# Kernel optimization log

Measured on AMD Instinct MI355X. Metric: run time of the kernel, lower is better.

The kernel has to match this reference:

```python
"""Two-layer hybrid streaming encoder trunk, one inference step for two request groups.

Layer i uses token mixer (i mod 2): 0 -> chunked gMLP spatial gating (mixer A), 1 -> stick-breaking
attention (mixer B). Each layer: x + W_out( mixer(RMSNorm(x)) * silu(gate) ), where one combined input
projection per layer produces the mixer inputs and the SiLU gate path. A final RMSNorm is applied.
All mixers are chunk-causal (CHUNK = 64); stick-breaking attention is strictly per-frame causal.

Inputs:
  x_prompt   (BATCH, SEQ, D_MODEL)        first SEQ frames of BATCH new streams (positions 0..SEQ-1)
  x_sample   (DEC_BATCH, DEC_SEQ, D_MODEL) next frames of DEC_BATCH running streams (positions PAST_LEN..)
  cache_sb_k (N_B_LAYERS, DEC_BATCH, PAST_LEN, SB_HEADS, SB_HEAD_DIM) stick-breaking keys of cached frames
  cache_sb_v (N_B_LAYERS, DEC_BATCH, PAST_LEN, SB_HEADS, SB_HEAD_DIM) stick-breaking values of cached frames
  weights (see setup_inputs)
Outputs (tuple):
  y_prompt      (BATCH, SEQ, D_MODEL)
  y_sample      (DEC_BATCH, DEC_SEQ, D_MODEL)
  k_prompt_new  (N_B_LAYERS, BATCH, SEQ, SB_HEADS, SB_HEAD_DIM)      K rows written by the prompt frames
  v_prompt_new  (N_B_LAYERS, BATCH, SEQ, SB_HEADS, SB_HEAD_DIM)      V rows written by the prompt frames
  k_sample_new  (N_B_LAYERS, DEC_BATCH, DEC_SEQ, SB_HEADS, SB_HEAD_DIM) K rows of the new frames
  v_sample_new  (N_B_LAYERS, DEC_BATCH, DEC_SEQ, SB_HEADS, SB_HEAD_DIM) V rows of the new frames
  gm_v_sample   (N_A_LAYERS, DEC_BATCH, DEC_SEQ, GM_WIDTH)  normalised gMLP v rows of the open 128-block
"""
import jax, jax.numpy as jnp
from jax import lax

D_MODEL = 2048
BATCH = 4
SEQ = 2048
DEPTH = 2
DEC_BATCH = 8
DEC_SEQ = 32
PAST_LEN = 1024

CHUNK = 64
N_MIXERS = 2
N_A_LAYERS = (DEPTH + 1) // 2
N_B_LAYERS = DEPTH // 2
EXPAND = 2
GM_WIDTH = EXPAND * D_MODEL
GM_BLOCK = 128
GM_GROUPS = 16
GM_GROUP_DIM = GM_WIDTH // GM_GROUPS
SB_HEADS = 16
SB_HEAD_DIM = D_MODEL // SB_HEADS
SB_WIDTH = SB_HEADS * SB_HEAD_DIM
SB_Q_BLOCK = 128
NORM_EPS = 1e-6
LN_EPS = 1e-5


def rms_norm(x, g):
    xf = x.astype(jnp.float32)
    y = xf * lax.rsqrt(jnp.mean(xf * xf, axis=-1, keepdims=True) + NORM_EPS)
    return (y * g.astype(jnp.float32)).astype(x.dtype)


def layer_norm(x, g, b):
    xf = x.astype(jnp.float32)
    mu = jnp.mean(xf, axis=-1, keepdims=True)
    xc = xf - mu
    var = jnp.mean(xc * xc, axis=-1, keepdims=True)
    y = xc * lax.rsqrt(var + LN_EPS) * g.astype(jnp.float32) + b.astype(jnp.float32)
    return y.astype(x.dtype)


def chunk_causal_mask(n):
    pos = jnp.arange(n)
    return (pos[None, :] // CHUNK) <= (pos[:, None] // CHUNK)


def gmlp_branch(h, w_in, ln_g, ln_b, w_s, b_s, w_out):
    """Chunked gMLP spatial gating. h: (B, L, D), L a multiple of GM_BLOCK or L <= GM_BLOCK starting a block.
    Returns (delta (B, L, D), normalised v rows (B, L, GM_WIDTH))."""
    bsz, seq_len, _ = h.shape
    blk = min(seq_len, GM_BLOCK)
    n_blk = seq_len // blk
    proj = jnp.einsum('bld,de->ble', h, w_in)
    u, v, z = jnp.split(proj, 3, axis=-1)
    u = jax.nn.gelu(u)
    v = layer_norm(jax.nn.gelu(v), ln_g, ln_b)
    w = w_s[:, :blk, :blk] * chunk_causal_mask(blk).astype(w_s.dtype)
    vb = v.reshape(bsz, n_blk, blk, GM_GROUPS, GM_GROUP_DIM)
    mixed = jnp.einsum('gts,bnsgc->bntgc', w, vb) + b_s[:, :blk].T[None, None, :, :, None]
    s = u * mixed.reshape(bsz, seq_len, GM_WIDTH)
    y = s * jax.nn.silu(z)
    return jnp.einsum('ble,ed->bld', y, w_out), v


def stick_breaking_attend(q, k, v, q_offset):
    """q: (B, Tq, H, Dh) at positions q_offset..q_offset+Tq-1; k, v: (B, Tk, H, Dh) at positions 0..Tk-1.
    o_t = sum_{s<t} beta_ts prod_{s<j<t} (1 - beta_tj) v_s, beta = sigmoid(q.k / sqrt(Dh))."""
    tq = q.shape[1]
    scale = SB_HEAD_DIM ** -0.5
    outs = []
    for start in range(0, tq, SB_Q_BLOCK):
        stop = min(start + SB_Q_BLOCK, tq)
        n_keys = q_offset + stop
        qb = q[:, start:stop].astype(jnp.float32)
        kb = k[:, :n_keys].astype(jnp.float32)
        vb = v[:, :n_keys].astype(jnp.float32)
        logits = jnp.einsum('bqhd,bkhd->bhqk', qb, kb) * scale
        t_pos = q_offset + jnp.arange(start, stop)
        s_pos = jnp.arange(n_keys)
        strict = s_pos[None, :] < t_pos[:, None]
        log_fail = jnp.where(strict, jax.nn.log_sigmoid(-logits), 0.0)
        later_fail = lax.cumsum(log_fail, axis=3, reverse=True) - log_fail
        weights = jnp.where(strict, jnp.exp(jax.nn.log_sigmoid(logits) + later_fail), 0.0)
        outs.append(jnp.einsum('bhqk,bkhd->bqhd', weights, vb))
    return jnp.concatenate(outs, axis=1).astype(v.dtype)


def sb_branch(h, w_in, w_out, cache_k, cache_v):
    """Stick-breaking attention branch with SiLU gate. cache_k/v: (B, P, H, Dh) or None.
    Returns (delta (B, L, D), new K rows, new V rows)."""
    bsz, seq_len, _ = h.shape
    proj = jnp.einsum('bld,de->ble', h, w_in)
    q, k, v, z = jnp.split(proj, 4, axis=-1)
    q = q.reshape(bsz, seq_len, SB_HEADS, SB_HEAD_DIM)
    k = k.reshape(bsz, seq_len, SB_HEADS, SB_HEAD_DIM)
    v = v.reshape(bsz, seq_len, SB_HEADS, SB_HEAD_DIM)
    if cache_k is None:
        o = stick_breaking_attend(q, k, v, 0)
    else:
        k_all = jnp.concatenate([cache_k.astype(k.dtype), k], axis=1)
        v_all = jnp.concatenate([cache_v.astype(v.dtype), v], axis=1)
        o = stick_breaking_attend(q, k_all, v_all, cache_k.shape[1])
    y = o.reshape(bsz, seq_len, SB_WIDTH) * jax.nn.silu(z)
    return jnp.einsum('ble,ed->bld', y, w_out), k, v


def setup_inputs(seed: int = 0) -> dict:
    key = jax.random.key(seed)
    ks = jax.random.split(key, 16)
    f32 = jnp.float32
    x_prompt = jax.random.normal(ks[0], (BATCH, SEQ, D_MODEL), f32)
    x_sample = jax.random.normal(ks[1], (DEC_BATCH, DEC_SEQ, D_MODEL), f32)
    cache_sb_k = jax.random.normal(ks[2], (N_B_LAYERS, DEC_BATCH, PAST_LEN, SB_HEADS, SB_HEAD_DIM), f32)
    cache_sb_v = jax.random.normal(ks[3], (N_B_LAYERS, DEC_BATCH, PAST_LEN, SB_HEADS, SB_HEAD_DIM), f32)
    norm_g = 1.0 + 0.02 * jax.random.normal(ks[4], (DEPTH, D_MODEL), f32)
    final_norm_g = 1.0 + 0.02 * jax.random.normal(ks[5], (D_MODEL,), f32)
    gm_w_in = jax.random.normal(ks[6], (N_A_LAYERS, D_MODEL, 3 * GM_WIDTH), f32) * D_MODEL ** -0.5
    gm_ln_g = 1.0 + 0.02 * jax.random.normal(ks[7], (N_A_LAYERS, GM_WIDTH), f32)
    gm_ln_b = 0.02 * jax.random.normal(ks[8], (N_A_LAYERS, GM_WIDTH), f32)
    gm_w_s = jax.random.normal(ks[9], (N_A_LAYERS, GM_GROUPS, GM_BLOCK, GM_BLOCK), f32) * GM_BLOCK ** -0.5
    gm_b_s = 1.0 + 0.02 * jax.random.normal(ks[10], (N_A_LAYERS, GM_GROUPS, GM_BLOCK), f32)
    gm_w_out = jax.random.normal(ks[11], (N_A_LAYERS, GM_WIDTH, D_MODEL), f32) * GM_WIDTH ** -0.5
    sb_w_in = jax.random.normal(ks[12], (N_B_LAYERS, D_MODEL, 4 * SB_WIDTH), f32) * D_MODEL ** -0.5
    sb_w_out = jax.random.normal(ks[13], (N_B_LAYERS, SB_WIDTH, D_MODEL), f32) * SB_WIDTH ** -0.5
    return {"x_prompt": x_prompt, "x_sample": x_sample, "cache_sb_k": cache_sb_k, "cache_sb_v": cache_sb_v,
            "norm_g": norm_g, "final_norm_g": final_norm_g,
            "gm_w_in": gm_w_in, "gm_ln_g": gm_ln_g, "gm_ln_b": gm_ln_b, "gm_w_s": gm_w_s, "gm_b_s": gm_b_s,
            "gm_w_out": gm_w_out, "sb_w_in": sb_w_in, "sb_w_out": sb_w_out}


def reference(x_prompt, x_sample, cache_sb_k, cache_sb_v, norm_g, final_norm_g,
              gm_w_in, gm_ln_g, gm_ln_b, gm_w_s, gm_b_s, gm_w_out, sb_w_in, sb_w_out):
    xp, xs = x_prompt, x_sample
    gm_v_rows = []
    kp_rows, vp_rows, ks_rows, vs_rows = [], [], [], []
    for i in range(DEPTH):
        hp = rms_norm(xp, norm_g[i])
        hs = rms_norm(xs, norm_g[i])
        j = i // N_MIXERS
        if i % N_MIXERS == 0:
            dp, _ = gmlp_branch(hp, gm_w_in[j], gm_ln_g[j], gm_ln_b[j], gm_w_s[j], gm_b_s[j], gm_w_out[j])
            ds, v_new = gmlp_branch(hs, gm_w_in[j], gm_ln_g[j], gm_ln_b[j], gm_w_s[j], gm_b_s[j], gm_w_out[j])
            gm_v_rows.append(v_new)
        else:
            dp, kp, vp = sb_branch(hp, sb_w_in[j], sb_w_out[j], None, None)
            ds, kn, vn = sb_branch(hs, sb_w_in[j], sb_w_out[j], cache_sb_k[j], cache_sb_v[j])
            kp_rows.append(kp)
            vp_rows.append(vp)
            ks_rows.append(kn)
            vs_rows.append(vn)
        xp = xp + dp
        xs = xs + ds
    y_prompt = rms_norm(xp, final_norm_g)
    y_sample = rms_norm(xs, final_norm_g)
    k_prompt_new = jnp.stack(kp_rows)
    v_prompt_new = jnp.stack(vp_rows)
    k_sample_new = jnp.stack(ks_rows)
    v_sample_new = jnp.stack(vs_rows)
    gm_v_sample = jnp.stack(gm_v_rows)
    return (y_prompt, y_sample, k_prompt_new, v_prompt_new, k_sample_new, v_sample_new, gm_v_sample)
```

## Files before the change

### kernel.hip

```cpp
#include <hip/hip_runtime.h>
#include <hip/hip_cooperative_groups.h>
#include <cstdio>
#include <cstdint>
namespace cg = cooperative_groups;

#define LAS __attribute__((address_space(3)))
typedef unsigned short bf16_t;
typedef short bf16x8 __attribute__((ext_vector_type(8)));
typedef short s16x4 __attribute__((ext_vector_type(4)));
typedef float f32x4 __attribute__((ext_vector_type(4)));
typedef float f32x2 __attribute__((ext_vector_type(2)));
typedef unsigned u32x4 __attribute__((ext_vector_type(4)));
typedef unsigned u32x2 __attribute__((ext_vector_type(2)));

constexpr int DM = 2048, MP = 8192, MS = 256, MT = MP + MS;
constexpr int GW = 4096, N1 = 3 * GW, N3 = 4 * DM;
constexpr size_t MiB = 1u << 20;
constexpr size_t WS_CTL = 0;
constexpr size_t WS_W1T = 4 * MiB, WS_W2T = 52 * MiB, WS_W3T = 68 * MiB, WS_W4T = 100 * MiB;
constexpr size_t WS_RA = 108 * MiB;
constexpr size_t WS_RB = 141 * MiB;
constexpr size_t WS_LNP = 339 * MiB;
constexpr size_t WS_SS1 = 344 * MiB;
constexpr size_t WS_SS2 = 346 * MiB;
// ... 7 lines not shown
    float* out; unsigned char* ws;
};

__device__ __forceinline__ unsigned cvt_pk_bf16(float lo, float hi) { unsigned r; asm volatile("v_cvt_pk_bf16_f32 %0, %1, %2" : "=v"(r) : "v"(lo), "v"(hi)); return r; }
__device__ __forceinline__ void st_wt16(void* ptr, u32x4 v) { asm volatile("global_store_dwordx4 %0, %1, off sc1\n\ts_nop 1" :: "v"(ptr), "v"(v) : "memory"); }
__device__ __forceinline__ void st_wt8(void* ptr, u32x2 v) { asm volatile("global_store_dwordx2 %0, %1, off sc1" :: "v"(ptr), "v"(v) : "memory"); }
__device__ __forceinline__ void st_wt4(void* ptr, unsigned v) { asm volatile("global_store_dword %0, %1, off sc1" :: "v"(ptr), "v"(v) : "memory"); }
__device__ __forceinline__ float bf_lo(unsigned w) { return __uint_as_float(w << 16); }
__device__ __forceinline__ float bf_hi(unsigned w) { return __uint_as_float(w & 0xffff0000u); }
__device__ __forceinline__ float fast_sigmoid_mul(float x, float arg) { return x * __builtin_amdgcn_rcpf(1.0f + __builtin_amdgcn_exp2f(-1.4426950408889634f * arg)); }
__device__ __forceinline__ float gelu_tanh(float x) { return fast_sigmoid_mul(x, x * (1.5957691216057308f + 0.07135481627260025f * x * x)); }
__device__ __forceinline__ float silu(float x) { return fast_sigmoid_mul(x, x); }
__device__ __forceinline__ f32x2 exp2_2(f32x2 a) { f32x2 r; r.x = __builtin_amdgcn_exp2f(a.x); r.y = __builtin_amdgcn_exp2f(a.y); return r; }
__device__ __forceinline__ f32x2 rcp_2(f32x2 a) { f32x2 r; r.x = __builtin_amdgcn_rcpf(a.x); r.y = __builtin_amdgcn_rcpf(a.y); return r; }
__device__ __forceinline__ f32x2 gelu_den2(f32x2 x) { return exp2_2(x * ((x * x) * (-0.10294324f) + (-2.3022082f))) + 1.0f; }
__device__ __forceinline__ f32x2 silu_den2(f32x2 x) { return exp2_2(x * (-1.4426950408889634f)) + 1.0f; }
__device__ __forceinline__ f32x2 gelu2(f32x2 x) { return x * rcp_2(gelu_den2(x)); }
__device__ __forceinline__ f32x2 silu2(f32x2 x) { return x * rcp_2(silu_den2(x)); }
__device__ __forceinline__ f32x2 guz2(f32x2 u, f32x2 z) { return (u * z) * rcp_2(gelu_den2(u) * silu_den2(z)); }
__device__ __forceinline__ float wave_sum(float v) {
#pragma unroll
    for (int o = 1; o < 64; o <<= 1) v += __shfl_xor(v, o);
    return v;
}

namespace pg8 {
constexpr int BM = 256, BK = 64, HALF = 128, HTB = HALF * BK * 2, STAGE_BYTES = 8 * HTB, NXCD = 8, WGM = 8;
__host__ __device__ __forceinline__ int lds_byte(int r, int c) { const int st = (r >> 4) * 2 + (c >> 5), rr = r & 15, cc = c & 31, ob = rr * 64 + cc * 2; return st * 1024 + (ob ^ (((ob >> 9) & 1) << 5)); }
__host__ __device__ __forceinline__ void stage_rc(int b, int& R, int& C) { const int st = b / 1024, sb = b % 1024, swz = sb ^ (((sb >> 9) & 1) << 5); R = (st >> 1) * 16 + swz / 64; C = (st & 1) * 32 + (swz % 64) / 2; }
__host__ __device__ __forceinline__ int perm32(int rho) { const int n = rho >> 4, i = rho & 15; return 8 * (i >> 2) + 4 * n + (i & 3); }
struct Unit { int pm, pn; };
struct Gemm { const bf16_t* A; const bf16_t* Bt; int M, N, K; };
struct StaticOrder {
    static constexpr bool PUBLISH = false; unsigned* cnt = nullptr;
    int nM, nN, nwg, G, c;
    __host__ __device__ void init(int M, int N, int G_, int c_) { nM = M / BM; nN = N / BM; nwg = nM * nN; G = G_; c = c_; }
    __host__ __device__ bool next(int i, Unit& u) const {
        const long L = (long)i * G + c; if (L >= nwg) return false;
        int wgid = (int)L; { const int q = nwg / NXCD, r = nwg % NXCD, xcd = wgid % NXCD, off = wgid / NXCD; wgid = (xcd < r ? xcd * (q + 1) : r * (q + 1) + (xcd - r) * q) + off; }
        const int nig = WGM * nN, gid = wgid / nig, fm = gid * WGM, gsz = (nM - fm) < WGM ? (nM - fm) : WGM;
        u.pm = fm + ((wgid % nig) % gsz); u.pn = (wgid % nig) / gsz; return true;
    }
    __device__ __forceinline__ void a_ready(const Unit&) const {}
    __device__ __forceinline__ void done(const Unit&) const {}
};
__device__ __forceinline__ void panel_publish(unsigned* cnt, int pm) {
    asm volatile("s_waitcnt vmcnt(0)" ::: "memory");
    __builtin_amdgcn_s_barrier();
    if (threadIdx.x < 64) {
        __builtin_amdgcn_fence(__ATOMIC_RELEASE, "agent");
        asm volatile("s_waitcnt vmcnt(0)" ::: "memory");
        if (threadIdx.x == 0) __hip_atomic_fetch_add(cnt + 64 * pm, 1u, __ATOMIC_RELAXED, __HIP_MEMORY_SCOPE_AGENT);
    }
}
__device__ __forceinline__ void panel_publish_wt(unsigned* cnt, int pm) {
    asm volatile("s_waitcnt vmcnt(0)" ::: "memory");
    __builtin_amdgcn_s_barrier();
    if (threadIdx.x == 0) __hip_atomic_fetch_add(cnt + 64 * pm, 1u, __ATOMIC_RELAXED, __HIP_MEMORY_SCOPE_AGENT);
}
__device__ __forceinline__ void panel_wait_wave0(unsigned* cnt, int pm, unsigned need) {
    unsigned polls = 0;
    while ((unsigned)__builtin_amdgcn_readfirstlane(__hip_atomic_load(cnt + 64 * pm, __ATOMIC_RELAXED, __HIP_MEMORY_SCOPE_AGENT)) < need) {
        __builtin_amdgcn_s_sleep(2);
        if (++polls > (1u << 22)) break;
    }
    __builtin_amdgcn_fence(__ATOMIC_ACQUIRE, "agent");
    asm volatile("s_waitcnt vmcnt(0)" ::: "memory");
}
struct OrderG1 {
    static constexpr bool PUBLISH = true;
    StaticOrder P; unsigned* cnt; int G, c;
    __device__ void init(int G_, int c_, unsigned* cnt_) { P.init(8192, 12288, G_, c_); G = G_; c = c_; cnt = cnt_; }
    __device__ bool next(int i, Unit& u) const { const int L = i * G + c; if (L < 1536) return P.next(i, u); if (L < 1584) { u.pm = 32; u.pn = L - 1536; return true; } return false; }
    __device__ __forceinline__ void a_ready(const Unit&) const {}
    __device__ __forceinline__ void done(const Unit& u) const { panel_publish_wt(cnt, u.pm); }
};
struct OrderG2 {
    static constexpr bool PUBLISH = true;
    StaticOrder P; unsigned* cnt; int G, c;
    __device__ void init(int G_, int c_, unsigned* cnt_) { P.init(8192, 2048, G_, c_); G = G_; c = c_; cnt = cnt_; }
    __device__ bool next(int i, Unit& u) const { const int L = i * G + c; if (L < 256) return P.next(i, u); if (L < 264) { u.pm = 32; u.pn = L - 256; return true; } return false; }
    __device__ __forceinline__ void a_ready(const Unit&) const {}
    __device__ __forceinline__ void done(const Unit& u) const { panel_publish_wt(cnt, u.pm); }
};
struct OrderG3 {
    static constexpr bool PUBLISH = false;
    StaticOrder P; unsigned* cnt; int G, c;
    __device__ void init(int G_, int c_, unsigned* cnt_) { P.init(8192, 8192, G_, c_); G = G_; c = c_; cnt = cnt_; }
    __device__ bool next(int i, Unit& u) const {
        if (G == 256) {
            if (i < 3) return P.next(i, u);
            if (i == 3) { if (c < 8) return false; return P.next(3, u); }
            if (i == 4) { if (c >= 8 && c < 16) { StaticOrder Q = P; Q.c = c - 8; return Q.next(3, u); } if (c >= 16 && c < 48) { u.pm = 32; u.pn = c - 16; return true; } }
            return false;
        }
        const int L = i * G + c; if (L < 1024) return P.next(i, u); if (L < 1056) { u.pm = 32; u.pn = L - 1024; return true; } return false;
    }
    __device__ __forceinline__ void a_ready(const Unit& u) const {
        if (threadIdx.x < 64) panel_wait_wave0(cnt, u.pm, 8u);
        asm volatile("" ::: "memory"); __builtin_amdgcn_s_barrier(); asm volatile("" ::: "memory");
    }
    __device__ __forceinline__ void done(const Unit&) const {}
};
struct OrderG4 {
    static constexpr bool PUBLISH = false;
    StaticOrder P; unsigned* cnt; int G, c;
    __device__ void init(int G_, int c_, unsigned* cnt_) { P.init(8192, 2048, G_, c_); G = G_; c = c_; cnt = cnt_; }
    __device__ bool next(int i, Unit& u) const {
        if (G == 256) { if (c < 8) { if (i == 0) { u.pm = 32; u.pn = c; return true; } return i == 1 ? P.next(0, u) : false; } return i == 0 ? P.next(0, u) : false; }
        const int L = i * G + c; if (L < 256) return P.next(i, u); if (L < 264) { u.pm = 32; u.pn = L - 256; return true; } return false;
    }
    __device__ __forceinline__ void a_ready(const Unit& u) const {
        if (threadIdx.x < 64) panel_wait_wave0(cnt, u.pm, u.pm == 32 ? 128u : 16u);
        asm volatile("" ::: "memory"); __builtin_amdgcn_s_barrier(); asm volatile("" ::: "memory");
    }
    __device__ __forceinline__ void done(const Unit&) const {}
};

template <class Epi, class Sched, bool ALIGN_EPI = true>
__device__ __forceinline__ void gemm_phase(LAS unsigned char* lds, const Gemm g, const Sched& S, const Epi& E) {
    int tid_ = threadIdx.x; asm volatile("" : "+v"(tid_)); const int tid = tid_, wid = __builtin_amdgcn_readfirstlane(tid >> 6), lane = tid & 63, wr = wid >> 2, wc = wid & 3, fr = lane & 15, fq = lane >> 4;
    const int K = g.K, nt = K / BK;
    unsigned voffA[2], voffB[2];
#pragma unroll
    for (int i = 0; i < 2; ++i) { int R, C; stage_rc(tid * 16 + i * 8192, R, C); const int Rb = Epi::PERM ? ((R & ~31) + perm32(R & 31)) : R;
        voffA[i] = (unsigned)(R * K + C) * 2u; voffB[i] = (unsigned)(Rb * K + C) * 2u; }
    const size_t kstep = (size_t)(BK * 2);
    const size_t hstep = (size_t)HALF * K * 2;
    const size_t tstep = 2 * hstep;
    const unsigned ldsw = (unsigned)wid * 1024u;
    const int aoff = lds_byte(wr * 64 + fr, fq * 8), boff = lds_byte(wc * 32 + fr, fq * 8);
#define PG8_SA(b, h) (((b) * 2 + (h)) * HTB)
#define PG8_SB(b, h) ((4 + (b) * 2 + (h)) * HTB)
#define PG8_STAGE(bufoff, gbase, voff) do { _Pragma("unroll") for (int _i = 0; _i < 2; ++_i) \
        __builtin_amdgcn_global_load_lds((const unsigned*)((const char*)(gbase) + (voff)[_i]), (LAS unsigned*)(lds + (bufoff) + ldsw + _i * 8192), 16, 0, 0); } while (0)
#define PG8_LDA(dst, b, h) do { _Pragma("unroll") for (int m = 0; m < 4; ++m) _Pragma("unroll") for (int k = 0; k < 2; ++k) dst[m][k] = *(const LAS bf16x8*)(lds + PG8_SA(b, h) + aoff + m * 2048 + k * 1024); } while (0)
#define PG8_LDB(dst, b, h) do { _Pragma("unroll") for (int n = 0; n < 2; ++n) _Pragma("unroll") for (int k = 0; k < 2; ++k) dst[n][k] = *(const LAS bf16x8*)(lds + PG8_SB(b, h) + boff + n * 2048 + k * 1024); } while (0)
#define PG8_MMA(ai, bj, At, Bt) do { __builtin_amdgcn_s_setprio(1); _Pragma("unroll") for (int m = 0; m < 4; ++m) _Pragma("unroll") for (int n = 0; n < 2; ++n) _Pragma("unroll") for (int k = 0; k < 2; ++k) \
        acc[ai][bj][m][n] = __builtin_amdgcn_mfma_f32_16x16x32_bf16(Bt[n][k], At[m][k], acc[ai][bj][m][n], 0, 0, 0); __builtin_amdgcn_s_setprio(0); } while (0)
#define PG8_WAIT_V(n) asm volatile("s_waitcnt vmcnt(" #n ")" ::: "memory")
#define PG8_WAIT_L(n) asm volatile("s_waitcnt lgkmcnt(" #n ")" ::: "memory")
#define PG8_BAR __builtin_amdgcn_s_barrier()
#define PG8_SCHED __builtin_amdgcn_sched_barrier(0)
    Unit cur, nxt; int ui = 0; int pend = -1;
    if (!S.next(0, cur)) return;
    f32x4 acc[2][2][4][2];
#pragma unroll
    for (int a = 0; a < 2; ++a)
#pragma unroll
        for (int b = 0; b < 2; ++b)
#pragma unroll
            for (int m = 0; m < 4; ++m)
#pragma unroll
                for (int n = 0; n < 2; ++n) acc[a][b][m][n] = (f32x4){0.f, 0.f, 0.f, 0.f};
    bf16x8 At[4][2], B0[2][2], B1[2][2];
    const char* cA = (const char*)g.A + (size_t)cur.pm * tstep; const char* cB = (const char*)g.Bt + (size_t)cur.pn * tstep;
    S.a_ready(cur);
    PG8_STAGE(PG8_SB(0, 0), cB, voffB); PG8_STAGE(PG8_SB(0, 1), cB + hstep, voffB); PG8_STAGE(PG8_SA(0, 0), cA, voffA); PG8_STAGE(PG8_SA(0, 1), cA + hstep, voffA);
    if (wr == 1) PG8_BAR;
    PG8_WAIT_V(2); PG8_BAR;
    PG8_STAGE(PG8_SB(1, 0), cB + kstep, voffB); PG8_STAGE(PG8_SA(1, 0), cA + kstep, voffA); PG8_STAGE(PG8_SB(1, 1), cB + hstep + kstep, voffB);
    PG8_WAIT_V(6); PG8_BAR;
    for (;;) {
        const bool has_next = S.next(ui + 1, nxt);
        const char* nA = has_next ? (const char*)g.A + (size_t)nxt.pm * tstep : cA; const char* nB = has_next ? (const char*)g.Bt + (size_t)nxt.pn * tstep : cB;
        for (int t = 0; t < nt; t += 2) {
            const bool last = (t == nt - 2);
            const char* a1 = cA + (size_t)(t + 1) * kstep;
            const char* a2 = last ? nA : cA + (size_t)(t + 2) * kstep; const char* b2 = last ? nB : cB + (size_t)(t + 2) * kstep;
            const char* a3 = a2 + kstep; const char* b3 = b2 + kstep;
            if (last && has_next) S.a_ready(nxt);
            if (Sched::PUBLISH && last && pend >= 0) {
                if (tid == 0) __hip_atomic_fetch_add(S.cnt + 64 * pend, 1u, __ATOMIC_RELAXED, __HIP_MEMORY_SCOPE_AGENT);
                pend = -1;
            }
            PG8_LDB(B0, 0, 0); PG8_LDB(B1, 0, 1); PG8_SCHED; PG8_LDA(At, 0, 0); PG8_STAGE(PG8_SA(1, 1), a1 + hstep, voffA);
            PG8_WAIT_V(8); PG8_WAIT_L(0); PG8_BAR; PG8_MMA(0, 0, At, B0); PG8_MMA(0, 1, At, B1); PG8_BAR; PG8_SCHED;
            PG8_LDA(At, 0, 1); PG8_STAGE(PG8_SB(0, 0), b2, voffB); PG8_STAGE(PG8_SB(0, 1), b2 + hstep, voffB); PG8_STAGE(PG8_SA(0, 0), a2, voffA);
            PG8_WAIT_V(8); PG8_WAIT_L(0); PG8_BAR; PG8_MMA(1, 0, At, B0); PG8_MMA(1, 1, At, B1); PG8_BAR; PG8_SCHED;
            PG8_LDB(B0, 1, 0); PG8_LDB(B1, 1, 1); PG8_SCHED; PG8_LDA(At, 1, 0); PG8_STAGE(PG8_SA(0, 1), a2 + hstep, voffA);
            PG8_WAIT_V(8); PG8_WAIT_L(0); PG8_BAR; PG8_MMA(0, 0, At, B0); PG8_MMA(0, 1, At, B1); PG8_BAR; PG8_SCHED;
            PG8_LDA(At, 1, 1); PG8_STAGE(PG8_SB(1, 0), b3, voffB); PG8_STAGE(PG8_SB(1, 1), b3 + hstep, voffB); PG8_STAGE(PG8_SA(1, 0), a3, voffA);
            PG8_WAIT_V(8); PG8_WAIT_L(0); PG8_BAR; PG8_MMA(1, 0, At, B0); PG8_MMA(1, 1, At, B1); PG8_BAR; PG8_SCHED;
        }
        if constexpr (ALIGN_EPI) { if (wr == 0) PG8_BAR; }
        E(acc, cur, wr, wc, fr, fq); if (Sched::PUBLISH) pend = cur.pm;
        if (!has_next) break;
#pragma unroll
        for (int a = 0; a < 2; ++a)
#pragma unroll
            for (int b = 0; b < 2; ++b)
#pragma unroll
                for (int m = 0; m < 4; ++m)
#pragma unroll
                    for (int n = 0; n < 2; ++n) acc[a][b][m][n] = (f32x4){0.f, 0.f, 0.f, 0.f};
        cur = nxt; cA = nA; cB = nB; ++ui;
        if constexpr (ALIGN_EPI) { if (wr == 1) PG8_BAR; }
    }
    PG8_WAIT_V(0);
    if constexpr (!ALIGN_EPI) { if (wr == 0) PG8_BAR; }
    PG8_BAR;
    if (Sched::PUBLISH && pend >= 0 && tid == 0) __hip_atomic_fetch_add(S.cnt + 64 * pend, 1u, __ATOMIC_RELAXED, __HIP_MEMORY_SCOPE_AGENT);
#undef PG8_SA
#undef PG8_SB
#undef PG8_STAGE
#undef PG8_LDA
#undef PG8_LDB
#undef PG8_MMA
#undef PG8_WAIT_V
#undef PG8_WAIT_L
#undef PG8_BAR
#undef PG8_SCHED
}
}

struct EpiG1 {
    static constexpr bool PERM = true;
    bf16_t* rb; f32x2* lnp; LAS f32x2* red;
    __device__ __forceinline__ void operator()(const f32x4 (&acc)[2][2][4][2], const pg8::Unit& u, int wr, int wc, int fr, int fq) const {
        const int row0 = u.pm * 256 + wr * 64 + fr;
        if (u.pn < 32) {
            const int col0 = u.pn * 128 + wc * 32 + 8 * fq;
#pragma unroll
            for (int ai = 0; ai < 2; ++ai)
#pragma unroll
                for (int m = 0; m < 4; ++m) {
                    const int row = row0 + ai * 128 + m * 16;
                    const f32x4 u0 = acc[ai][0][m][0], u1 = acc[ai][0][m][1], z0 = acc[ai][1][m][0], z1 = acc[ai][1][m][1];
                    const f32x2 a = guz2((f32x2){u0[0], u0[1]}, (f32x2){z0[0], z0[1]}), b = guz2((f32x2){u0[2], u0[3]}, (f32x2){z0[2], z0[3]});
                    const f32x2 c = guz2((f32x2){u1[0], u1[1]}, (f32x2){z1[0], z1[1]}), d = guz2((f32x2){u1[2], u1[3]}, (f32x2){z1[2], z1[3]});
                    u32x4 w; w.x = cvt_pk_bf16(a.x, a.y); w.y = cvt_pk_bf16(b.x, b.y); w.z = cvt_pk_bf16(c.x, c.y); w.w = cvt_pk_bf16(d.x, d.y);
                    st_wt16(rb + (size_t)row * GW + col0, w);
                }
        } else {
            const int pv = u.pn - 32;
// ... 106 lines not shown
            }
    }
};
struct EpiG3 {
    static constexpr bool PERM = true;
    bf16_t* rb; const float* ss1; float* out;
    __device__ __forceinline__ void operator()(const f32x4 (&acc)[2][2][4][2], const pg8::Unit& u, int wr, int wc, int fr, int fq) const {
        const int t = u.pn >> 3;
        bf16_t* base = rb + (size_t)t * SZ_D;
        const int row0 = u.pm * 256 + wr * 64 + fr, col0 = (u.pn & 7) * 256 + wc * 32 + 8 * fq;
#pragma unroll
        for (int ai = 0; ai < 2; ++ai)
#pragma unroll
            for (int m = 0; m < 4; ++m) {
                const int row = row0 + ai * 128 + m * 16;
                const f32x4 pa = *(const f32x4*)(ss1 + (size_t)row * 32 + 8 * fq), pb = *(const f32x4*)(ss1 + (size_t)row * 32 + 8 * fq + 4);
                float s = ((pa[0] + pa[1]) + (pa[2] + pa[3])) + ((pb[0] + pb[1]) + (pb[2] + pb[3]));
                s += __shfl_xor(s, 16); s += __shfl_xor(s, 32);
                float rinv = __builtin_amdgcn_rsqf(s * (1.0f / DM) + 1e-6f);
                if (t == 0) rinv *= 0.08838834764831845f * 1.4426950408889634f;
                bf16_t* rowp = base + (size_t)row * DM + col0;
                float* fo = nullptr;
                if (t == 1) fo = out + (row < MP ? O_KP + (size_t)row * DM : O_KS + (size_t)(row - MP) * DM) + col0;
                if (t == 2) fo = out + (row < MP ? O_VP + (size_t)row * DM : O_VS + (size_t)(row - MP) * DM) + col0;
#pragma unroll
                for (int bj = 0; bj < 2; ++bj) {
                    f32x4 v0 = acc[ai][bj][m][0] * rinv, v1 = acc[ai][bj][m][1] * rinv;
                    if (t == 3) {
                        const f32x2 a = silu2((f32x2){v0[0], v0[1]}), b = silu2((f32x2){v0[2], v0[3]}), c = silu2((f32x2){v1[0], v1[1]}), d = silu2((f32x2){v1[2], v1[3]});
                        v0 = (f32x4){a.x, a.y, b.x, b.y}; v1 = (f32x4){c.x, c.y, d.x, d.y};
                    }
                    if (t == 1 || t == 2) { *(f32x4*)(fo + bj * 128) = v0; *(f32x4*)(fo + bj * 128 + 4) = v1; }
                    u32x4 w; w.x = cvt_pk_bf16(v0[0], v0[1]); w.y = cvt_pk_bf16(v0[2], v0[3]); w.z = cvt_pk_bf16(v1[0], v1[1]); w.w = cvt_pk_bf16(v1[2], v1[3]);
                    *(u32x4*)(rowp + bj * 128) = w;
                }
            }
    }
};

__device__ __forceinline__ void p0_transpose_item(const float* W, int K, int N, bf16_t* WT, const float* gk, LAS float* scr, int item, int lane, bool w1map) {
    const int nblk = N / 32, kb = item / nblk, nb = item % nblk, k0 = 64 * kb, n0 = 32 * nb;
    int nd0 = n0;
    if (w1map) { if (n0 < GW) nd0 = (n0 >> 7) * 256 + (n0 & 127); else if (n0 < 2 * GW) nd0 = 2 * GW + (n0 - GW); else { const int c = n0 - 2 * GW; nd0 = (c >> 7) * 256 + 128 + (c & 127); } }
    float wv[32];
#pragma unroll
    for (int i = 0; i < 32; ++i) wv[i] = W[(size_t)(k0 + 2 * i + (lane >> 5)) * N + n0 + (lane & 31)];
    if (gk) {
#pragma unroll
        for (int i = 0; i < 32; ++i) wv[i] *= gk[k0 + 2 * i + (lane >> 5)];
    }
#pragma unroll
    for (int i = 0; i < 32; ++i) scr[(2 * i + (lane >> 5)) * 33 + (lane & 31)] = wv[i];
    asm volatile("s_waitcnt lgkmcnt(0)" ::: "memory");
    const int c = lane & 7;
#pragma unroll
    for (int j = 0; j < 4; ++j) { const int n = (lane >> 3) + 8 * j; const LAS float* s = scr + (8 * c) * 33 + n;
        u32x4 o; o.x = cvt_pk_bf16(s[0 * 33], s[1 * 33]); o.y = cvt_pk_bf16(s[2 * 33], s[3 * 33]); o.z = cvt_pk_bf16(s[4 * 33], s[5 * 33]); o.w = cvt_pk_bf16(s[6 * 33], s[7 * 33]);
        *(u32x4*)(WT + (size_t)(nd0 + n) * K + k0 + 8 * c) = o; }
    asm volatile("s_waitcnt lgkmcnt(0)" ::: "memory");
}
__device__ __forceinline__ void p0_prologue(const Params& p, LAS unsigned char* lds, int G) {
    int tid_ = threadIdx.x; asm volatile("" : "+v"(tid_)); const int tid = tid_, lane = tid & 63, wave = tid >> 6;
    LAS float* scr = (LAS float*)(lds + wave * 16384);
    const int gw = blockIdx.x * 8 + wave, NGW = G * 8;
    bf16_t* W1T = (bf16_t*)(p.ws + WS_W1T); bf16_t* W2T = (bf16_t*)(p.ws + WS_W2T); bf16_t* W3T = (bf16_t*)(p.ws + WS_W3T); bf16_t* W4T = (bf16_t*)(p.ws + WS_W4T);
    constexpr int I1 = (DM / 64) * (N1 / 32), I2 = (GW / 64) * (DM / 32), I3 = (DM / 64) * (N3 / 32), I4 = (DM / 64) * (DM / 32);
    bf16_t* h0 = (bf16_t*)(p.ws + WS_RA);
// ... 90 lines not shown
        for (int ks = 0; ks < 4; ++ks) {
            bf16x8 af[4], bfr[4];
#pragma unroll
            for (int m = 0; m < 4; ++m) af[m] = *(const LAS bf16x8*)(Wl + (64 * wr + 16 * m + fr) * MIX_WP + 32 * ks + 8 * fq);
#pragma unroll
            for (int n = 0; n < 4; ++n) {
                const LAS bf16_t* a0 = Vl + (32 * ks + 8 * fq + (fr >> 2)) * MIX_VP + 64 * wc + 16 * n + 4 * (fr & 3);
                const s16x4 lo = __builtin_amdgcn_ds_read_tr16_b64_v4i16((LAS s16x4*)a0), hi = __builtin_amdgcn_ds_read_tr16_b64_v4i16((LAS s16x4*)(a0 + 4 * MIX_VP));
                bfr[n] = (bf16x8){lo[0], lo[1], lo[2], lo[3], hi[0], hi[1], hi[2], hi[3]};
            }
#pragma unroll
            for (int m = 0; m < 4; ++m)
#pragma unroll
                for (int n = 0; n < 4; ++n) acc[m][n] = __builtin_amdgcn_mfma_f32_16x16x32_bf16(bfr[n], af[m], acc[m][n], 0, 0, 0);
        }
#pragma unroll
        for (int m = 0; m < 4; ++m) {
#pragma unroll
            for (int n = 0; n < 4; ++n) {
                const f32x4 a = acc[m][n] + bias[m]; const u32x2 u2 = ur[m][n];
                u32x2 w; w.x = cvt_pk_bf16(bf_lo(u2.x) * a[0], bf_hi(u2.x) * a[1]); w.y = cvt_pk_bf16(bf_lo(u2.y) * a[2], bf_hi(u2.y) * a[3]);
                if (!dry) *(u32x2*)(gup + (size_t)m * 16 * GW + 16 * n) = w;
            }
        }
        if (tid == 0) misc[0] = nticket;
    }
}

constexpr int AT_P = 136;
constexpr int AT_K_OFF = 0, AT_V_OFF = 64 * AT_P * 2, AT_MISC_OFF = 2 * 64 * AT_P * 2;
constexpr int AT_ITEMS = 512 + 128;
__device__ __forceinline__ void attn_phase(const Params& p, LAS unsigned char* lds, int cidx) {
    int tid_ = threadIdx.x; asm volatile("" : "+v"(tid_)); const int tid = tid_, wid = __builtin_amdgcn_readfirstlane(tid >> 6), lane = tid & 63, fr = lane & 15, fq = lane >> 4;
    const bf16_t* qb = (const bf16_t*)(p.ws + WS_RB) + 2 * SZ_D; const bf16_t* kb = qb + SZ_D; const bf16_t* vb = qb + 2 * SZ_D; const bf16_t* sz1 = qb + 3 * SZ_D; bf16_t* y1 = (bf16_t*)(p.ws + WS_RB);
    unsigned* ctr = (unsigned*)(p.ws + WS_CTL) + cidx; unsigned* pcnt = (unsigned*)(p.ws + WS_CTL) + 8192;
    LAS bf16_t* Kl = (LAS bf16_t*)(lds + AT_K_OFF); LAS bf16_t* Vl = (LAS bf16_t*)(lds + AT_V_OFF); volatile LAS int* misc = (volatile LAS int*)(lds + AT_MISC_OFF);
    int prev_pm = -1, cur_pm = -1;
    for (;;) {
        __syncthreads();
        if (tid == 0) misc[0] = (int)atomicAdd(ctr, 1u);
        __syncthreads();
        const int item = misc[0];
        if (item >= AT_ITEMS) break;
        prev_pm = cur_pm;
        const bool smp = item < 128;
        int b, h, x, kt_hi, qrow0, tpos0; size_t krow0;
        if (!smp) { const int it = item - 128; x = it >> 6; const int bh = it & 63; b = bh >> 4; h = bh & 15; kt_hi = 4 * x + 3; qrow0 = b * 2048 + x * 256 + 32 * wid; tpos0 = x * 256 + 32 * wid; krow0 = (size_t)b * 2048; cur_pm = b * 8 + x; }
        else { x = 0; const int bh = item; b = bh >> 4; h = bh & 15; kt_hi = 16; qrow0 = MP + b * 32; tpos0 = 1024; krow0 = 0; cur_pm = 32; }
        const bool active = !smp || wid == 0;
        bf16x8 qf[2][4];
#pragma unroll
        for (int mt = 0; mt < 2; ++mt)
#pragma unroll
            for (int kk = 0; kk < 4; ++kk) qf[mt][kk] = *(const bf16x8*)(qb + (size_t)(qrow0 + 16 * mt + fr) * DM + h * 128 + 32 * kk + 8 * fq);
        f32x4 o[2][8];
#pragma unroll
        for (int mt = 0; mt < 2; ++mt)
#pragma unroll
            for (int dt = 0; dt < 8; ++dt) o[mt][dt] = (f32x4){0.f, 0.f, 0.f, 0.f};
        float C[2] = {0.f, 0.f};
        bool wdone = !active;
        if (lane == 0) misc[8 + wid] = wdone ? 1 : 0;
        f32x4 pf[2][4];
        if (!smp) {
#pragma unroll
            for (int i = 0; i < 2; ++i) { const int cid = tid + 512 * i, key = cid >> 4, d8 = (cid & 15) * 8; const size_t off = (krow0 + kt_hi * 64 + key) * DM + h * 128 + d8;
                pf[i][0] = __builtin_bit_cast(f32x4, *(const u32x4*)(kb + off)); pf[i][2] = __builtin_bit_cast(f32x4, *(const u32x4*)(vb + off)); }
        }
        for (int kt = kt_hi; kt >= 0; --kt) {
            __syncthreads();
            {
                int alld = 1;
#pragma unroll
                for (int w = 0; w < 8; ++w) alld &= misc[8 + w];
                if (alld) break;
            }
#pragma unroll
            for (int i = 0; i < 2; ++i) {
                const int cid = tid + 512 * i, key = cid >> 4, d8 = (cid & 15) * 8;
                u32x4 kwv, vwv;
                if (!smp) { kwv = __builtin_bit_cast(u32x4, pf[i][0]); vwv = __builtin_bit_cast(u32x4, pf[i][2]); }
                else if (kt == 16) {
                    if (key < 32) { const size_t off = (size_t)(MP + b * 32 + key) * DM + h * 128 + d8; kwv = *(const u32x4*)(kb + off); vwv = *(const u32x4*)(vb + off); }
                    else { kwv = (u32x4){0u, 0u, 0u, 0u}; vwv = kwv; }
                } else {
                    const f32x4 k0 = pf[i][0], k1 = pf[i][1], v0 = pf[i][2], v1 = pf[i][3];
                    kwv.x = cvt_pk_bf16(k0[0], k0[1]); kwv.y = cvt_pk_bf16(k0[2], k0[3]); kwv.z = cvt_pk_bf16(k1[0], k1[1]); kwv.w = cvt_pk_bf16(k1[2], k1[3]);
                    vwv.x = cvt_pk_bf16(v0[0], v0[1]); vwv.y = cvt_pk_bf16(v0[2], v0[3]); vwv.z = cvt_pk_bf16(v1[0], v1[1]); vwv.w = cvt_pk_bf16(v1[2], v1[3]);
                }
                *(LAS u32x4*)(Kl + key * AT_P + d8) = kwv; *(LAS u32x4*)(Vl + key * AT_P + d8) = vwv;
            }
            if (kt > 0) {
#pragma unroll
                for (int i = 0; i < 2; ++i) {
                    const int cid = tid + 512 * i, key = cid >> 4, d8 = (cid & 15) * 8;
                    if (!smp) { const size_t off = (krow0 + (kt - 1) * 64 + key) * DM + h * 128 + d8; pf[i][0] = __builtin_bit_cast(f32x4, *(const u32x4*)(kb + off)); pf[i][2] = __builtin_bit_cast(f32x4, *(const u32x4*)(vb + off)); }
                    else { const size_t off = (((size_t)b * 1024 + (kt - 1) * 64 + key) * 16 + h) * 128 + d8;
                        pf[i][0] = *(const f32x4*)(p.ck + off); pf[i][1] = *(const f32x4*)(p.ck + off + 4); pf[i][2] = *(const f32x4*)(p.cv + off); pf[i][3] = *(const f32x4*)(p.cv + off + 4); }
                }
            }
            __syncthreads();
            if (!wdone && kt * 64 < tpos0 + 31) {
                f32x4 st[2][4];
#pragma unroll
                for (int mt = 0; mt < 2; ++mt)
#pragma unroll
                    for (int n = 0; n < 4; ++n) st[mt][n] = (f32x4){0.f, 0.f, 0.f, 0.f};
#pragma unroll
                for (int kk = 0; kk < 4; ++kk)
#pragma unroll
                    for (int n = 0; n < 4; ++n) {
                        const bf16x8 kf = *(const LAS bf16x8*)(Kl + (16 * (fr >> 2) + 4 * n + (fr & 3)) * AT_P + 32 * kk + 8 * fq);
                        st[0][n] = __builtin_amdgcn_mfma_f32_16x16x32_bf16(kf, qf[0][kk], st[0][n], 0, 0, 0);
                        st[1][n] = __builtin_amdgcn_mfma_f32_16x16x32_bf16(kf, qf[1][kk], st[1][n], 0, 0, 0);
                    }
                bf16x8 pb[2][2];
                {
                    const int s0 = kt * 64 + 16 * fq, tq0 = tpos0 + fr, tq1 = tpos0 + 16 + fr;
                    f32x2 run = (f32x2){0.f, 0.f};
#pragma unroll
                    for (int idx = 15; idx >= 0; --idx) {
                        const f32x2 xv = (f32x2){st[0][idx >> 2][idx & 3], st[1][idx >> 2][idx & 3]};
                        const f32x2 ax = __builtin_elementwise_abs(xv);
                        f32x2 e; e.x = __builtin_amdgcn_exp2f(-ax.x); e.y = __builtin_amdgcn_exp2f(-ax.y);
// ... 38 lines not shown
                        const bf16x8 vf = (bf16x8){lo[0], lo[1], lo[2], lo[3], hi[0], hi[1], hi[2], hi[3]};
                        o[0][dt] = __builtin_amdgcn_mfma_f32_16x16x32_bf16(vf, pb[0][k2], o[0][dt], 0, 0, 0);
                        o[1][dt] = __builtin_amdgcn_mfma_f32_16x16x32_bf16(vf, pb[1][k2], o[1][dt], 0, 0, 0);
                    }
                if (__builtin_amdgcn_ballot_w64(C[0] < -160.f && C[1] < -160.f) == ~0ull) { wdone = true;     if (lane == 0) misc[8 + wid] = 1; }
            }
        }
        asm volatile("s_waitcnt vmcnt(0)" ::: "memory");
        __syncthreads();
        if (tid == 0 && prev_pm >= 0) __hip_atomic_fetch_add(pcnt + 64 * prev_pm, 1u, __ATOMIC_RELAXED, __HIP_MEMORY_SCOPE_AGENT);
        if (active) {
#pragma unroll
            for (int mt = 0; mt < 2; ++mt)
#pragma unroll
                for (int dt = 0; dt < 8; ++dt) {
                    const size_t off = (size_t)(qrow0 + 16 * mt + fr) * DM + h * 128 + 16 * dt + 4 * fq;
                    const u32x2 zr = *(const u32x2*)(sz1 + off); const f32x4 a = o[mt][dt];
                    u32x2 w; w.x = cvt_pk_bf16(a[0] * bf_lo(zr.x), a[1] * bf_hi(zr.x)); w.y = cvt_pk_bf16(a[2] * bf_lo(zr.y), a[3] * bf_hi(zr.y));
                    st_wt8(y1 + off, w);
                }
        }
        if (smp) {
            asm volatile("s_waitcnt vmcnt(0)" ::: "memory");
            __syncthreads();
            if (tid == 0) __hip_atomic_fetch_add(pcnt + 64 * 32, 1u, __ATOMIC_RELAXED, __HIP_MEMORY_SCOPE_AGENT);
            cur_pm = -1;
        }
    }
    asm volatile("s_waitcnt vmcnt(0)" ::: "memory");
    __syncthreads();
    if (tid == 0 && cur_pm >= 0) __hip_atomic_fetch_add(pcnt + 64 * cur_pm, 1u, __ATOMIC_RELAXED, __HIP_MEMORY_SCOPE_AGENT);
}

__device__ __forceinline__ void final_phase(const Params& p, int G) {
    int tid_ = threadIdx.x; asm volatile("" : "+v"(tid_)); const int tid = tid_, lane = tid & 63, wave = tid >> 6;
    const float* ss2 = (const float*)(p.ws + WS_SS2);
    for (int m = blockIdx.x * 8 + wave; m < MT; m += G * 8) {
        const float s = wave_sum(lane < 32 ? ss2[(size_t)m * 32 + lane] : 0.f);
        const float rinv = __builtin_amdgcn_rsqf(s * (1.0f / DM) + 1e-6f);
        float* row = p.out + (size_t)m * DM;
#pragma unroll
        for (int j = 0; j < 8; ++j) { const f32x4 v = *(const f32x4*)(row + 4 * lane + 256 * j), gg = *(const f32x4*)(p.fng + 4 * lane + 256 * j); *(f32x4*)(row + 4 * lane + 256 * j) = v * rinv * gg; }
    }
}


#define XB_TMO      128
#define XB_XCNT(j)  (256  + 64 * (j))
#define XB_XSUB(j)  (1280 + 64 * (j))
#define XB_XGEN(j)  (2304 + 64 * (j))
#define XB_TOP      3328
#define XB_TOPGEN   3392
#define XCD_BAR_WORDS 3456
#define XB_SPIN_CAP (1u << 20)
__device__ __forceinline__ unsigned xb_ld(unsigned* p)              { return __hip_atomic_load(p, __ATOMIC_RELAXED, __HIP_MEMORY_SCOPE_AGENT); }
__device__ __forceinline__ unsigned xb_add(unsigned* p, unsigned v) { return __hip_atomic_fetch_add(p, v, __ATOMIC_RELAXED, __HIP_MEMORY_SCOPE_AGENT); }
__device__ __forceinline__ unsigned xb_xcc_id() { return (unsigned)__builtin_amdgcn_s_getreg((3 << 11) | 20) & 0xFu; }
#define XB_SPIN(cond, bar) do { unsigned _sp = 0; while (cond) { __builtin_amdgcn_s_sleep(1); \
    if ((++_sp & 255u) == 0u) { if (xb_ld(&(bar)[XB_TMO])) break; if (_sp > XB_SPIN_CAP) { atomicAdd(&(bar)[XB_TMO], 1u); break; } } } } while (0)
struct XcdBarrier { unsigned* bar; unsigned x; volatile LAS unsigned* st; };
__device__ __forceinline__ XcdBarrier xcd_barrier_post(unsigned* bar, volatile LAS unsigned* st) {
    XcdBarrier b; b.bar = bar; b.x = xb_xcc_id(); b.st = st;
    if (threadIdx.x == 0) (void)xb_add(&bar[XB_XCNT(b.x)], 1u);
    return b;
}
__device__ __forceinline__ void xcd_barrier_complete(unsigned* bar, unsigned x, unsigned& nloc, unsigned& nx) {
// ... 41 lines not shown
#ifndef DUP
#define DUP 0
#endif
constexpr int LDS_BYTES = 131072 + 4096 + 8192;
__global__ void __launch_bounds__(512, 2) fwd_megakernel(Params p) {
    extern __shared__ __attribute__((aligned(16))) unsigned char lds_raw[];
    LAS unsigned char* lds = (LAS unsigned char*)lds_raw;
    cg::grid_group grid = cg::this_grid();
    const int G = gridDim.x;
    bf16_t* RA = (bf16_t*)(p.ws + WS_RA); bf16_t* RB = (bf16_t*)(p.ws + WS_RB);
    volatile LAS unsigned* xst = (volatile LAS unsigned*)(lds + 131072 + 2048);
    if (threadIdx.x < 4) xst[threadIdx.x] = 0u;
    __syncthreads();
    const XcdBarrier xbar = xcd_barrier_post((unsigned*)(p.ws + WS_CTL) + 1024, xst);
    p0_prologue(p, lds, G);
    if (DUP == 1) { __syncthreads(); p0_prologue(p, lds, G); }
    if (p.ws == nullptr) grid.sync();
    xcd_barrier(xbar);
    {
        pg8::Gemm g{RA, (const bf16_t*)(p.ws + WS_W1T), MT, N1, DM}; pg8::OrderG1 S; S.init(G, (int)blockIdx.x, (unsigned*)(p.ws + WS_CTL) + 11264);
        EpiG1 E{RB, (f32x2*)(p.ws + WS_LNP), (LAS f32x2*)(lds + 131072 + 4096)};
        pg8::gemm_phase<EpiG1, pg8::OrderG1>(lds, g, S, E);
    }
    mix_phase(p, lds, G, false);
    xcd_barrier(xbar);
    {
        unsigned* cnt = (unsigned*)(p.ws + WS_CTL) + 5120;
        {
            pg8::Gemm g{RB, (const bf16_t*)(p.ws + WS_W2T), MT, DM, GW}; pg8::OrderG2 S; S.init(G, (int)blockIdx.x, cnt);
            EpiRes<true> E{p.xp, p.xs, p.out, RA, (float*)(p.ws + WS_SS1)};
            pg8::gemm_phase<EpiRes<true>, pg8::OrderG2>(lds, g, S, E);
        }
        {
            pg8::Gemm g{RA, (const bf16_t*)(p.ws + WS_W3T), MT, N3, DM}; pg8::OrderG3 S; S.init(G, (int)blockIdx.x, cnt);
            EpiG3 E{RB + 2 * SZ_D, (const float*)(p.ws + WS_SS1), p.out};
            pg8::gemm_phase<EpiG3, pg8::OrderG3>(lds, g, S, E);
        }
    }
    xcd_barrier(xbar);
    if (!(G == 256 && blockIdx.x < 8)) attn_phase(p, lds, 0);
    if (G == 256) {
        pg8::Gemm g{RB, (const bf16_t*)(p.ws + WS_W4T), MT, DM, DM}; pg8::OrderG4 S; S.init(G, (int)blockIdx.x, (unsigned*)(p.ws + WS_CTL) + 8192);
        EpiFinal E{p.out, (float*)(p.ws + WS_SS2), p.fng, (unsigned*)(p.ws + WS_CTL) + 14336};
        pg8::gemm_phase<EpiFinal, pg8::OrderG4>(lds, g, S, E);
        return;
    }
    {
        pg8::Gemm g{RB, (const bf16_t*)(p.ws + WS_W4T), MT, DM, DM}; pg8::OrderG4 S; S.init(G, (int)blockIdx.x, (unsigned*)(p.ws + WS_CTL) + 8192);
        EpiRes<false> E{nullptr, nullptr, p.out, nullptr, (float*)(p.ws + WS_SS2)};
        pg8::gemm_phase<EpiRes<false>, pg8::OrderG4>(lds, g, S, E);
    }
    xcd_barrier(xbar);
    final_phase(p, G);
}

extern "C" void kernel_launch(void* const* d_in, const int* in_sizes, int n_in, void* d_out, int out_size, void* d_ws, size_t ws_size, hipStream_t stream) {
    static int grid_blocks = 0;
    if (!grid_blocks) {
        int dev = 0, cus = 0, per_cu = 0;
        (void)hipGetDevice(&dev);
        (void)hipDeviceGetAttribute(&cus, hipDeviceAttributeMultiprocessorCount, dev);
        (void)hipFuncSetAttribute((const void*)fwd_megakernel, hipFuncAttributeMaxDynamicSharedMemorySize, LDS_BYTES);
        (void)hipOccupancyMaxActiveBlocksPerMultiprocessor(&per_cu, (const void*)fwd_megakernel, 512, LDS_BYTES);
        if (per_cu < 1) per_cu = 1;
        grid_blocks = cus * per_cu;
        if (ws_size < 348 * MiB) fprintf(stderr, "kernel_launch: workspace too small: %zu\n", ws_size);
    }
    (void)hipMemsetAsync((char*)d_ws + WS_CTL, 0, 131072, stream);
    Params p{};
    p.xp = (const float*)d_in[0]; p.xs = (const float*)d_in[1]; p.ck = (const float*)d_in[2]; p.cv = (const float*)d_in[3]; p.norm_g = (const float*)d_in[4]; p.fng = (const float*)d_in[5];
    p.w1 = (const float*)d_in[6]; p.lng = (const float*)d_in[7]; p.lnb = (const float*)d_in[8]; p.wsp = (const float*)d_in[9]; p.bsp = (const float*)d_in[10]; p.w2 = (const float*)d_in[11];
    p.w3 = (const float*)d_in[12]; p.w4 = (const float*)d_in[13]; p.out = (float*)d_out; p.ws = (unsigned char*)d_ws;
    void* args[] = {&p};
    hipError_t e = hipLaunchCooperativeKernel((void*)fwd_megakernel, dim3(grid_blocks), dim3(512), args, LDS_BYTES, stream);
    if (e != hipSuccess) fprintf(stderr, "cooperative launch failed: %s (grid %d)\n", hipGetErrorString(e), grid_blocks);
}
```

Measured before the change: 1.132 ms.

## Replace grid barrier before attention with per-panel G3 completion counters

```diff
diff --git a/kernel.hip b/kernel.hip
--- a/kernel.hip
+++ b/kernel.hip
@@ -63,7 +63,7 @@
 struct Unit { int pm, pn; };
 struct Gemm { const bf16_t* A; const bf16_t* Bt; int M, N, K; };
 struct StaticOrder {
-    static constexpr bool PUBLISH = false; unsigned* cnt = nullptr;
+    static constexpr bool PUBLISH = false; unsigned* cnt = nullptr; unsigned* pub = nullptr;
     int nM, nN, nwg, G, c;
     __host__ __device__ void init(int M, int N, int G_, int c_) { nM = M / BM; nN = N / BM; nwg = nM * nN; G = G_; c = c_; }
     __host__ __device__ bool next(int i, Unit& u) const {
@@ -100,29 +100,36 @@
 }
 struct OrderG1 {
     static constexpr bool PUBLISH = true;
-    StaticOrder P; unsigned* cnt; int G, c;
-    __device__ void init(int G_, int c_, unsigned* cnt_) { P.init(8192, 12288, G_, c_); G = G_; c = c_; cnt = cnt_; }
+    StaticOrder P; unsigned* cnt; unsigned* pub; int G, c;
+    __device__ void init(int G_, int c_, unsigned* cnt_) { P.init(8192, 12288, G_, c_); G = G_; c = c_; cnt = cnt_; pub = cnt_; }
     __device__ bool next(int i, Unit& u) const { const int L = i * G + c; if (L < 1536) return P.next(i, u); if (L < 1584) { u.pm = 32; u.pn = L - 1536; return true; } return false; }
     __device__ __forceinline__ void a_ready(const Unit&) const {}
     __device__ __forceinline__ void done(const Unit& u) const { panel_publish_wt(cnt, u.pm); }
 };
 struct OrderG2 {
     static constexpr bool PUBLISH = true;
-    StaticOrder P; unsigned* cnt; int G, c;
-    __device__ void init(int G_, int c_, unsigned* cnt_) { P.init(8192, 2048, G_, c_); G = G_; c = c_; cnt = cnt_; }
+    StaticOrder P; unsigned* cnt; unsigned* pub; int G, c;
+    __device__ void init(int G_, int c_, unsigned* cnt_) { P.init(8192, 2048, G_, c_); G = G_; c = c_; cnt = cnt_; pub = cnt_; }
     __device__ bool next(int i, Unit& u) const { const int L = i * G + c; if (L < 256) return P.next(i, u); if (L < 264) { u.pm = 32; u.pn = L - 256; return true; } return false; }
     __device__ __forceinline__ void a_ready(const Unit&) const {}
     __device__ __forceinline__ void done(const Unit& u) const { panel_publish_wt(cnt, u.pm); }
 };
 struct OrderG3 {
-    static constexpr bool PUBLISH = false;
-    StaticOrder P; unsigned* cnt; int G, c;
-    __device__ void init(int G_, int c_, unsigned* cnt_) { P.init(8192, 8192, G_, c_); G = G_; c = c_; cnt = cnt_; }
+    static constexpr bool PUBLISH = true;
+    StaticOrder P; unsigned* cnt; unsigned* pub; int G, c;
+    __device__ void init(int G_, int c_, unsigned* cnt_, unsigned* pub_) { P.init(8192, 8192, G_, c_); G = G_; c = c_; cnt = cnt_; pub = pub_; }
     __device__ bool next(int i, Unit& u) const {
         if (G == 256) {
-            if (i < 3) return P.next(i, u);
-            if (i == 3) { if (c < 8) return false; return P.next(3, u); }
-            if (i == 4) { if (c >= 8 && c < 16) { StaticOrder Q = P; Q.c = c - 8; return Q.next(3, u); } if (c >= 16 && c < 48) { u.pm = 32; u.pn = c - 16; return true; } }
+            if (i < 4) {
+                if (c < 8 && i >= 2) return false;
+                P.next(i, u);
+                if ((u.pm & 7) == 7 && (u.pn < 4 || (u.pn >= 8 && u.pn < 16))) {
+                    if (u.pn >= 8) { const int r = (u.pm >> 3) * 8 + (u.pn - 8); u.pm = 32; u.pn = r; }
+                    else { const int j = (u.pm >> 3) * 4 + u.pn; StaticOrder Q = P; Q.c = j & 7; Q.next(2 + (j >> 3), u); }
+                }
+                return true;
+            }
+            if (i == 4 && c >= 8 && c < 56) { const int r = c - 8; if (r < 32) { u.pm = 8 * (r >> 3) + 7; u.pn = 8 + (r & 7); } else { const int j = r - 32; u.pm = 8 * (j >> 2) + 7; u.pn = j & 3; } return true; }
             return false;
         }
         const int L = i * G + c; if (L < 1024) return P.next(i, u); if (L < 1056) { u.pm = 32; u.pn = L - 1024; return true; } return false;
@@ -135,7 +142,7 @@
 };
 struct OrderG4 {
     static constexpr bool PUBLISH = false;
-    StaticOrder P; unsigned* cnt; int G, c;
+    StaticOrder P; unsigned* cnt; unsigned* pub = nullptr; int G, c;
     __device__ void init(int G_, int c_, unsigned* cnt_) { P.init(8192, 2048, G_, c_); G = G_; c = c_; cnt = cnt_; }
     __device__ bool next(int i, Unit& u) const {
         if (G == 256) { if (c < 8) { if (i == 0) { u.pm = 32; u.pn = c; return true; } return i == 1 ? P.next(0, u) : false; } return i == 0 ? P.next(0, u) : false; }
@@ -201,8 +208,8 @@
             const char* a2 = last ? nA : cA + (size_t)(t + 2) * kstep; const char* b2 = last ? nB : cB + (size_t)(t + 2) * kstep;
             const char* a3 = a2 + kstep; const char* b3 = b2 + kstep;
             if (last && has_next) S.a_ready(nxt);
-            if (Sched::PUBLISH && last && pend >= 0) {
-                if (tid == 0) __hip_atomic_fetch_add(S.cnt + 64 * pend, 1u, __ATOMIC_RELAXED, __HIP_MEMORY_SCOPE_AGENT);
+            if (Sched::PUBLISH && t == 4 && pend >= 0) {
+                if (tid == 0) __hip_atomic_fetch_add(S.pub + 64 * pend, 1u, __ATOMIC_RELAXED, __HIP_MEMORY_SCOPE_AGENT);
                 pend = -1;
             }
             PG8_LDB(B0, 0, 0); PG8_LDB(B1, 0, 1); PG8_SCHED; PG8_LDA(At, 0, 0); PG8_STAGE(PG8_SA(1, 1), a1 + hstep, voffA);
@@ -231,7 +238,7 @@
     PG8_WAIT_V(0);
     if constexpr (!ALIGN_EPI) { if (wr == 0) PG8_BAR; }
     PG8_BAR;
-    if (Sched::PUBLISH && pend >= 0 && tid == 0) __hip_atomic_fetch_add(S.cnt + 64 * pend, 1u, __ATOMIC_RELAXED, __HIP_MEMORY_SCOPE_AGENT);
+    if (Sched::PUBLISH && pend >= 0 && tid == 0) __hip_atomic_fetch_add(S.pub + 64 * pend, 1u, __ATOMIC_RELAXED, __HIP_MEMORY_SCOPE_AGENT);
 #undef PG8_SA
 #undef PG8_SB
 #undef PG8_STAGE
@@ -404,7 +411,7 @@
                     }
                     if (t == 1 || t == 2) { *(f32x4*)(fo + bj * 128) = v0; *(f32x4*)(fo + bj * 128 + 4) = v1; }
                     u32x4 w; w.x = cvt_pk_bf16(v0[0], v0[1]); w.y = cvt_pk_bf16(v0[2], v0[3]); w.z = cvt_pk_bf16(v1[0], v1[1]); w.w = cvt_pk_bf16(v1[2], v1[3]);
-                    *(u32x4*)(rowp + bj * 128) = w;
+                    st_wt16(rowp + bj * 128, w);
                 }
             }
     }
@@ -561,8 +568,10 @@
 constexpr int AT_ITEMS = 512 + 128;
 __device__ __forceinline__ void attn_phase(const Params& p, LAS unsigned char* lds, int cidx) {
     int tid_ = threadIdx.x; asm volatile("" : "+v"(tid_)); const int tid = tid_, wid = __builtin_amdgcn_readfirstlane(tid >> 6), lane = tid & 63, fr = lane & 15, fq = lane >> 4;
-    const bf16_t* qb = (const bf16_t*)(p.ws + WS_RB) + 2 * SZ_D; const bf16_t* kb = qb + SZ_D; const bf16_t* vb = qb + 2 * SZ_D; const bf16_t* sz1 = qb + 3 * SZ_D; bf16_t* y1 = (bf16_t*)(p.ws + WS_RB);
-    unsigned* ctr = (unsigned*)(p.ws + WS_CTL) + cidx; unsigned* pcnt = (unsigned*)(p.ws + WS_CTL) + 8192;
+    const bf16_t* qb = (const bf16_t*)(p.ws + WS_RB) + 2 * SZ_D; const bf16_t* kb = qb + SZ_D; const bf16_t* vb = qb + 2 * SZ_D; const bf16_t* sz1 = qb + 3 * SZ_D; bf16_t* y1 = (bf16_t*)(p.ws + WS_W1T);
+    unsigned* ctr = (unsigned*)(p.ws + WS_CTL) + cidx; unsigned* pcnt = (unsigned*)(p.ws + WS_CTL) + 8192; unsigned* g3cnt = (unsigned*)(p.ws + WS_CTL) + 20480;
+    unsigned long long pseen = 0ull;
+#define AT_ENSURE(pm_) do { const int _pm = (pm_); if (!((pseen >> _pm) & 1ull)) { if (tid < 64) pg8::panel_wait_wave0(g3cnt, _pm, 32u); __syncthreads(); pseen |= 1ull << _pm; } } while (0)
     LAS bf16_t* Kl = (LAS bf16_t*)(lds + AT_K_OFF); LAS bf16_t* Vl = (LAS bf16_t*)(lds + AT_V_OFF); volatile LAS int* misc = (volatile LAS int*)(lds + AT_MISC_OFF);
     int prev_pm = -1, cur_pm = -1;
     for (;;) {
@@ -577,6 +586,7 @@
         if (!smp) { const int it = item - 128; x = it >> 6; const int bh = it & 63; b = bh >> 4; h = bh & 15; kt_hi = 4 * x + 3; qrow0 = b * 2048 + x * 256 + 32 * wid; tpos0 = x * 256 + 32 * wid; krow0 = (size_t)b * 2048; cur_pm = b * 8 + x; }
         else { x = 0; const int bh = item; b = bh >> 4; h = bh & 15; kt_hi = 16; qrow0 = MP + b * 32; tpos0 = 1024; krow0 = 0; cur_pm = 32; }
         const bool active = !smp || wid == 0;
+        AT_ENSURE(cur_pm);
         bf16x8 qf[2][4];
 #pragma unroll
         for (int mt = 0; mt < 2; ++mt)
@@ -619,6 +629,7 @@
                 }
                 *(LAS u32x4*)(Kl + key * AT_P + d8) = kwv; *(LAS u32x4*)(Vl + key * AT_P + d8) = vwv;
             }
+            if (kt > 0 && !smp) AT_ENSURE(b * 8 + ((kt - 1) >> 2));
             if (kt > 0) {
 #pragma unroll
                 for (int i = 0; i < 2; ++i) {
@@ -723,6 +734,7 @@
     if (tid == 0 && cur_pm >= 0) __hip_atomic_fetch_add(pcnt + 64 * cur_pm, 1u, __ATOMIC_RELAXED, __HIP_MEMORY_SCOPE_AGENT);
 }
 
+#undef AT_ENSURE
 __device__ __forceinline__ void final_phase(const Params& p, int G) {
     int tid_ = threadIdx.x; asm volatile("" : "+v"(tid_)); const int tid = tid_, lane = tid & 63, wave = tid >> 6;
     const float* ss2 = (const float*)(p.ws + WS_SS2);
@@ -830,21 +842,20 @@
             pg8::gemm_phase<EpiRes<true>, pg8::OrderG2>(lds, g, S, E);
         }
         {
-            pg8::Gemm g{RA, (const bf16_t*)(p.ws + WS_W3T), MT, N3, DM}; pg8::OrderG3 S; S.init(G, (int)blockIdx.x, cnt);
+            pg8::Gemm g{RA, (const bf16_t*)(p.ws + WS_W3T), MT, N3, DM}; pg8::OrderG3 S; S.init(G, (int)blockIdx.x, cnt, (unsigned*)(p.ws + WS_CTL) + 20480);
             EpiG3 E{RB + 2 * SZ_D, (const float*)(p.ws + WS_SS1), p.out};
             pg8::gemm_phase<EpiG3, pg8::OrderG3>(lds, g, S, E);
         }
     }
-    xcd_barrier(xbar);
     if (!(G == 256 && blockIdx.x < 8)) attn_phase(p, lds, 0);
     if (G == 256) {
-        pg8::Gemm g{RB, (const bf16_t*)(p.ws + WS_W4T), MT, DM, DM}; pg8::OrderG4 S; S.init(G, (int)blockIdx.x, (unsigned*)(p.ws + WS_CTL) + 8192);
+        pg8::Gemm g{(const bf16_t*)(p.ws + WS_W1T), (const bf16_t*)(p.ws + WS_W4T), MT, DM, DM}; pg8::OrderG4 S; S.init(G, (int)blockIdx.x, (unsigned*)(p.ws + WS_CTL) + 8192);
         EpiFinal E{p.out, (float*)(p.ws + WS_SS2), p.fng, (unsigned*)(p.ws + WS_CTL) + 14336};
         pg8::gemm_phase<EpiFinal, pg8::OrderG4>(lds, g, S, E);
         return;
     }
     {
-        pg8::Gemm g{RB, (const bf16_t*)(p.ws + WS_W4T), MT, DM, DM}; pg8::OrderG4 S; S.init(G, (int)blockIdx.x, (unsigned*)(p.ws + WS_CTL) + 8192);
+        pg8::Gemm g{(const bf16_t*)(p.ws + WS_W1T), (const bf16_t*)(p.ws + WS_W4T), MT, DM, DM}; pg8::OrderG4 S; S.init(G, (int)blockIdx.x, (unsigned*)(p.ws + WS_CTL) + 8192);
         EpiRes<false> E{nullptr, nullptr, p.out, nullptr, (float*)(p.ws + WS_SS2)};
         pg8::gemm_phase<EpiRes<false>, pg8::OrderG4>(lds, g, S, E);
     }
```

After: 1.084 ms. 1.04x faster.
